# Optimization experiments

Measured on AMD Instinct MI355X. Metric: run time of the kernel, lower is better.

Reference implementation:

```python
"""Hybrid bidirectional encoder block (Hymba-style parallel head groups).

Each layer: RMSNorm -> ONE combined input projection whose columns are split
between (A) differential-attention heads with symmetric ALiBi and (B) a
bidirectional RG-LRU (Griffin) recurrent branch with a centred width-4
depthwise conv and a GeLU gate -> concat of both groups -> ONE output
projection -> residual; then RMSNorm -> SwiGLU FFN -> residual. One final RMSNorm.

Inputs : x_prompt (BATCH, SEQ, D_MODEL), x_sample (DEC_BATCH, DEC_SEQ, D_MODEL),
         per-layer weights stacked on a leading DEPTH axis.
Outputs: (y_prompt (BATCH, SEQ, D_MODEL), y_sample (DEC_BATCH, DEC_SEQ, D_MODEL)).
"""
import math
import jax, jax.numpy as jnp
from jax import lax

D_MODEL = 1024
BATCH = 16
SEQ = 2048
DEPTH = 1
DEC_BATCH = 8
DEC_SEQ = 4096

MIX_WIDTH = D_MODEL
ATT_WIDTH = MIX_WIDTH // 2
LRU_WIDTH = MIX_WIDTH - ATT_WIDTH
N_ATT_HEADS = 4
HEAD_DV = ATT_WIDTH // N_ATT_HEADS
HEAD_DK = HEAD_DV // 2
QK_WIDTH = N_ATT_HEADS * 2 * HEAD_DK
N_LRU_BLOCKS = 8
LRU_BLOCK = LRU_WIDTH // N_LRU_BLOCKS
CONV_W = 4
CONV_PAD_L = 2
RG_C = 8.0
D_FF = ((8 * D_MODEL // 3 + 255) // 256) * 256
IN_WIDTH = 2 * QK_WIDTH + ATT_WIDTH + 2 * LRU_WIDTH
Q_BLOCK = 128
NORM_EPS = 1e-6


def rmsnorm(x, g):
    xf = x.astype(jnp.float32)
    y = xf * lax.rsqrt(jnp.mean(xf * xf, axis=-1, keepdims=True) + NORM_EPS)
    return (y * g.astype(jnp.float32)).astype(x.dtype)


def alibi_slopes(n):
    return jnp.asarray([2.0 ** (-8.0 * (h + 1) / n) for h in range(n)], dtype=jnp.float32)


def diff_attention(q, k, v, lam):
    """q, k: (B,S,H,2,DK); v: (B,S,H,DV); lam: scalar. Bidirectional, ALiBi."""
    B, S = q.shape[0], q.shape[1]
    nb = S // Q_BLOCK
    scale = 1.0 / math.sqrt(HEAD_DK)
    slopes = alibi_slopes(N_ATT_HEADS)
    qb = q.reshape(B, nb, Q_BLOCK, N_ATT_HEADS, 2, HEAD_DK).transpose(1, 0, 2, 3, 4, 5)
    starts = jnp.arange(nb, dtype=jnp.int32) * Q_BLOCK
    kpos = jnp.arange(S, dtype=jnp.int32)

    def block(args):
        qblk, start = args
        s = jnp.einsum('bqhmd,bkhmd->bhmqk', qblk, k,
                       preferred_element_type=jnp.float32) * scale
        qpos = start + jnp.arange(Q_BLOCK, dtype=jnp.int32)
        dist = jnp.abs(qpos[:, None] - kpos[None, :]).astype(jnp.float32)
        s = s - slopes[None, :, None, None, None] * dist[None, None, None]
        p = jax.nn.softmax(s, axis=-1)
        w = p[:, :, 0] - lam * p[:, :, 1]
        return jnp.einsum('bhqk,bkhd->bqhd', w.astype(v.dtype), v)

    o = lax.map(block, (qb, starts))
    return o.transpose(1, 0, 2, 3, 4).reshape(B, S, N_ATT_HEADS, HEAD_DV)


def centred_dwconv(x, w, b):
    """x: (B,S,C); w: (CONV_W,C); output t sees x[t-2..t+1]."""
    S = x.shape[1]
    xp = jnp.pad(x, ((0, 0), (CONV_PAD_L, CONV_W - 1 - CONV_PAD_L), (0, 0)))
    out = xp[:, 0:S] * w[0]
    for j in range(1, CONV_W):
        out = out + xp[:, j:j + S] * w[j]
    return out + b


def _lin_combine(left, right):
    a1, b1 = left
    a2, b2 = right
    return a1 * a2, a2 * b1 + b2


def rg_lru(x, w_r, b_r, w_i, b_i, lam, reverse):
    """x: (B,S,W). h_t = a_t*h_{t-1} + sqrt(1-a_t^2)*(i_t*x_t), one direction."""
    B, S, W = x.shape
    xf = x.astype(jnp.float32)
    xb = xf.reshape(B, S, N_LRU_BLOCKS, LRU_BLOCK)
    r = jax.nn.sigmoid(jnp.einsum('bsnc,ncd->bsnd', xb, w_r.astype(jnp.float32)).reshape(B, S, W)
                       + b_r.astype(jnp.float32))
    i = jax.nn.sigmoid(jnp.einsum('bsnc,ncd->bsnd', xb, w_i.astype(jnp.float32)).reshape(B, S, W)
                       + b_i.astype(jnp.float32))
    log_a = -RG_C * r * jax.nn.softplus(-lam.astype(jnp.float32))
    a = jnp.exp(log_a)
    mult = jnp.sqrt(jnp.maximum(-jnp.expm1(2.0 * log_a), 1e-12))
    bterm = mult * (i * xf)
    _, h = lax.associative_scan(_lin_combine, (a, bterm), axis=1, reverse=reverse)
    return h


def encoder_layer(x, layer, norm_mix, w_in, conv_w, conv_b, w_rg, b_rg, w_ig, b_ig,
                  lru_lambda, lambda_q1, lambda_k1, lambda_q2, lambda_k2, subln_g,
                  w_out, norm_ffn, w_gate, w_up, w_down):
    B, S, _ = x.shape
    lam_init = 0.8 - 0.6 * math.exp(-0.3 * layer)
    h = rmsnorm(x, norm_mix)
    proj = h @ w_in
    q, k, v, xr, gate = jnp.split(
        proj, [QK_WIDTH, 2 * QK_WIDTH, 2 * QK_WIDTH + ATT_WIDTH,
               2 * QK_WIDTH + ATT_WIDTH + LRU_WIDTH], axis=-1)
    q = q.reshape(B, S, N_ATT_HEADS, 2, HEAD_DK)
    k = k.reshape(B, S, N_ATT_HEADS, 2, HEAD_DK)
    v = v.reshape(B, S, N_ATT_HEADS, HEAD_DV)
    f32 = jnp.float32
    lam = (jnp.exp(jnp.sum(lambda_q1.astype(f32) * lambda_k1.astype(f32)))
           - jnp.exp(jnp.sum(lambda_q2.astype(f32) * lambda_k2.astype(f32))) + lam_init)
    o = diff_attention(q, k, v, lam)
    o = rmsnorm(o, subln_g) * (1.0 - lam_init)
    o = o.reshape(B, S, ATT_WIDTH)
    xc = centred_dwconv(xr, conv_w, conv_b)
    hl = (rg_lru(xc, w_rg[0], b_rg[0], w_ig[0], b_ig[0], lru_lambda[0], False)
          + rg_lru(xc, w_rg[1], b_rg[1], w_ig[1], b_ig[1], lru_lambda[1], True))
    y_lru = hl.astype(x.dtype) * jax.nn.gelu(gate)
    x = x + jnp.concatenate([o.astype(x.dtype), y_lru], axis=-1) @ w_out
    h2 = rmsnorm(x, norm_ffn)
    x = x + (jax.nn.silu(h2 @ w_gate) * (h2 @ w_up)) @ w_down
    return x


def run_trunk(x, norm_mix, w_in, conv_w, conv_b, w_rg, b_rg, w_ig, b_ig, lru_lambda,
              lambda_q1, lambda_k1, lambda_q2, lambda_k2, subln_g, w_out, norm_ffn,
              w_gate, w_up, w_down, norm_final):
    for l in range(DEPTH):
        x = encoder_layer(x, l, norm_mix[l], w_in[l], conv_w[l], conv_b[l], w_rg[l], b_rg[l],
                          w_ig[l], b_ig[l], lru_lambda[l], lambda_q1[l], lambda_k1[l],
                          lambda_q2[l], lambda_k2[l], subln_g[l], w_out[l], norm_ffn[l],
                          w_gate[l], w_up[l], w_down[l])
    return rmsnorm(x, norm_final)


def setup_inputs(seed: int = 0) -> dict:
    key = jax.random.key(seed)
    ks = jax.random.split(key, 24)
    f32 = jnp.float32
    nrm = lambda k, shape, s: jax.random.normal(k, shape, f32) * s
    a8 = jax.random.uniform(ks[12], (DEPTH, 2, LRU_WIDTH), f32, 0.9, 0.999)
    a = a8 ** (1.0 / RG_C)
    lru_lambda = jnp.log(a) - jnp.log1p(-a)
    return {
        "x_prompt": nrm(ks[0], (BATCH, SEQ, D_MODEL), 1.0),
        "x_sample": nrm(ks[1], (DEC_BATCH, DEC_SEQ, D_MODEL), 1.0),
        "norm_mix": 1.0 + nrm(ks[2], (DEPTH, D_MODEL), 0.02),
        "w_in": nrm(ks[3], (DEPTH, D_MODEL, IN_WIDTH), D_MODEL ** -0.5),
        "conv_w": nrm(ks[4], (DEPTH, CONV_W, LRU_WIDTH), CONV_W ** -0.5),
        "conv_b": nrm(ks[5], (DEPTH, LRU_WIDTH), 0.02),
        "w_rg": nrm(ks[6], (DEPTH, 2, N_LRU_BLOCKS, LRU_BLOCK, LRU_BLOCK), LRU_BLOCK ** -0.5),
        "b_rg": nrm(ks[7], (DEPTH, 2, LRU_WIDTH), 0.02),
        "w_ig": nrm(ks[8], (DEPTH, 2, N_LRU_BLOCKS, LRU_BLOCK, LRU_BLOCK), LRU_BLOCK ** -0.5),
        "b_ig": nrm(ks[9], (DEPTH, 2, LRU_WIDTH), 0.02),
        "lru_lambda": lru_lambda,
        "lambda_q1": nrm(ks[10], (DEPTH, HEAD_DK), 0.1),
        "lambda_k1": nrm(ks[11], (DEPTH, HEAD_DK), 0.1),
        "lambda_q2": nrm(ks[13], (DEPTH, HEAD_DK), 0.1),
        "lambda_k2": nrm(ks[14], (DEPTH, HEAD_DK), 0.1),
        "subln_g": 1.0 + nrm(ks[15], (DEPTH, HEAD_DV), 0.02),
        "w_out": nrm(ks[16], (DEPTH, MIX_WIDTH, D_MODEL), MIX_WIDTH ** -0.5),
        "norm_ffn": 1.0 + nrm(ks[17], (DEPTH, D_MODEL), 0.02),
        "w_gate": nrm(ks[18], (DEPTH, D_MODEL, D_FF), D_MODEL ** -0.5),
        "w_up": nrm(ks[19], (DEPTH, D_MODEL, D_FF), D_MODEL ** -0.5),
        "w_down": nrm(ks[20], (DEPTH, D_FF, D_MODEL), D_FF ** -0.5),
        "norm_final": 1.0 + nrm(ks[21], (D_MODEL,), 0.02),
    }


def reference(x_prompt, x_sample, norm_mix, w_in, conv_w, conv_b, w_rg, b_rg, w_ig, b_ig,
              lru_lambda, lambda_q1, lambda_k1, lambda_q2, lambda_k2, subln_g, w_out,
              norm_ffn, w_gate, w_up, w_down, norm_final):
    y_prompt = run_trunk(x_prompt, norm_mix, w_in, conv_w, conv_b, w_rg, b_rg, w_ig, b_ig,
                         lru_lambda, lambda_q1, lambda_k1, lambda_q2, lambda_k2, subln_g,
                         w_out, norm_ffn, w_gate, w_up, w_down, norm_final)
    y_sample = run_trunk(x_sample, norm_mix, w_in, conv_w, conv_b, w_rg, b_rg, w_ig, b_ig,
                         lru_lambda, lambda_q1, lambda_k1, lambda_q2, lambda_k2, subln_g,
                         w_out, norm_ffn, w_gate, w_up, w_down, norm_final)
    return (y_prompt, y_sample)
```

## Files before the change

kernel.hip:

```cpp
#include <hip/hip_runtime.h>
#include <hip/hip_cooperative_groups.h>
#include <cstdio>
#include <cstdint>
namespace cg = cooperative_groups;

#define LAS __attribute__((address_space(3)))
typedef unsigned short bf16_t;
typedef short bf16x8 __attribute__((ext_vector_type(8)));
typedef short s16x4 __attribute__((ext_vector_type(4)));
typedef float f32x2 __attribute__((ext_vector_type(2)));
typedef float f32x4 __attribute__((ext_vector_type(4)));
typedef float f32x16 __attribute__((ext_vector_type(16)));
typedef unsigned u32x2 __attribute__((ext_vector_type(2)));
typedef unsigned u32x4 __attribute__((ext_vector_type(4)));

constexpr int DM = 1024, MTOK = 65536, NPROJ = 2560, DFF = 2816, NGU = 2 * DFF;
constexpr int PROMPT_ROWS = 32768, S_P = 2048, S_S = 4096;
constexpr int COL_Q = 0, COL_G = 512, COL_K = 1024, COL_V = 1536, COL_XR = 2048;
constexpr float EPS = 1e-6f;
constexpr float LOG2E = 1.4426950408889634f;
constexpr float QSCALE = 0.125f * LOG2E;
constexpr int NWAVES = 8, NTHREADS = 512;

constexpr size_t MiB = 1u << 20;
// ... 115 lines not shown
#define PG8_SB(b, h) ((4 + (b) * 2 + (h)) * HTB)
#define PG8_STAGE(bufoff, gbase, voff) do { _Pragma("unroll") for (int _i = 0; _i < 2; ++_i) \
        __builtin_amdgcn_global_load_lds((const unsigned*)((const char*)(gbase) + (voff)[_i]), (LAS unsigned*)(lds + (bufoff) + ldsw + _i * 8192), 16, 0, 0); } while (0)
#define PG8_LDA(dst, b, h) do { _Pragma("unroll") for (int m = 0; m < 4; ++m) _Pragma("unroll") for (int k = 0; k < 2; ++k) dst[m][k] = *(const LAS bf16x8*)(lds + PG8_SA(b, h) + aoff + m * 2048 + k * 1024); } while (0)
#define PG8_LDB(dst, b, h) do { _Pragma("unroll") for (int n = 0; n < 2; ++n) _Pragma("unroll") for (int k = 0; k < 2; ++k) dst[n][k] = *(const LAS bf16x8*)(lds + PG8_SB(b, h) + boff + n * 2048 + k * 1024); } while (0)
#define PG8_MMA(ai, bj, At, Bt) do { __builtin_amdgcn_s_setprio(1); _Pragma("unroll") for (int m = 0; m < 4; ++m) _Pragma("unroll") for (int n = 0; n < 2; ++n) _Pragma("unroll") for (int k = 0; k < 2; ++k) \
        acc[ai][bj][m][n] = __builtin_amdgcn_mfma_f32_16x16x32_bf16(Bt[n][k], At[m][k], acc[ai][bj][m][n], 0, 0, 0); __builtin_amdgcn_s_setprio(0); } while (0)
#define PG8_WAIT_V(n) asm volatile("s_waitcnt vmcnt(" #n ")" ::: "memory")
#define PG8_WAIT_L(n) asm volatile("s_waitcnt lgkmcnt(" #n ")" ::: "memory")
#define PG8_BAR __builtin_amdgcn_s_barrier()
#define PG8_SCHED __builtin_amdgcn_sched_barrier(0)
    Unit cur, nxt; int ui = 0;
    if (!S.next(0, cur)) return;
    f32x4 acc[2][2][4][2];
#pragma unroll
    for (int a = 0; a < 2; ++a)
#pragma unroll
        for (int b = 0; b < 2; ++b)
#pragma unroll
            for (int m = 0; m < 4; ++m)
#pragma unroll
                for (int n = 0; n < 2; ++n) acc[a][b][m][n] = (f32x4){0.f, 0.f, 0.f, 0.f};
    bf16x8 At[4][2], B0[2][2], B1[2][2];
    const char* cA = (const char*)g.A + (size_t)cur.pm * tstepA; const char* cB = (const char*)g.Bt + (size_t)cur.pn * tstepB;
    PG8_STAGE(PG8_SB(0, 0), cB, voffB); PG8_STAGE(PG8_SB(0, 1), cB + hstepB, voffB); PG8_STAGE(PG8_SA(0, 0), cA, voffA); PG8_STAGE(PG8_SA(0, 1), cA + hstepA, voffA);
    if (wr == 1) PG8_BAR;
    PG8_WAIT_V(2); PG8_BAR;
    PG8_STAGE(PG8_SB(1, 0), cB + kstep, voffB); PG8_STAGE(PG8_SA(1, 0), cA + kstep, voffA); PG8_STAGE(PG8_SB(1, 1), cB + hstepB + kstep, voffB);
    PG8_WAIT_V(6); PG8_BAR;
    for (;;) {
        const bool has_next = S.next(ui + 1, nxt);
        const char* nA = has_next ? (const char*)g.A + (size_t)nxt.pm * tstepA : cA; const char* nB = has_next ? (const char*)g.Bt + (size_t)nxt.pn * tstepB : cB;
        for (int t = 0; t < nt; t += 2) {
            const bool last = (t == nt - 2);
            const char* a1 = cA + (size_t)(t + 1) * kstep;
            const char* a2 = last ? nA : cA + (size_t)(t + 2) * kstep; const char* b2 = last ? nB : cB + (size_t)(t + 2) * kstep;
            const char* a3 = a2 + kstep; const char* b3 = b2 + kstep;
            PG8_LDB(B0, 0, 0); PG8_LDB(B1, 0, 1); PG8_SCHED; PG8_LDA(At, 0, 0); PG8_STAGE(PG8_SA(1, 1), a1 + hstepA, voffA);
            PG8_WAIT_V(8); PG8_WAIT_L(0); PG8_BAR; PG8_MMA(0, 0, At, B0); PG8_MMA(0, 1, At, B1); PG8_BAR; PG8_SCHED;
            PG8_LDA(At, 0, 1); PG8_STAGE(PG8_SB(0, 0), b2, voffB); PG8_STAGE(PG8_SB(0, 1), b2 + hstepB, voffB); PG8_STAGE(PG8_SA(0, 0), a2, voffA);
            PG8_WAIT_V(8); PG8_WAIT_L(0); PG8_BAR; PG8_MMA(1, 0, At, B0); PG8_MMA(1, 1, At, B1); PG8_BAR; PG8_SCHED;
            PG8_LDB(B0, 1, 0); PG8_LDB(B1, 1, 1); PG8_SCHED; PG8_LDA(At, 1, 0); PG8_STAGE(PG8_SA(0, 1), a2 + hstepA, voffA);
            PG8_WAIT_V(8); PG8_WAIT_L(0); PG8_BAR; PG8_MMA(0, 0, At, B0); PG8_MMA(0, 1, At, B1); PG8_BAR; PG8_SCHED;
            PG8_LDA(At, 1, 1); PG8_STAGE(PG8_SB(1, 0), b3, voffB); PG8_STAGE(PG8_SB(1, 1), b3 + hstepB, voffB); PG8_STAGE(PG8_SA(1, 0), a3, voffA);
            PG8_WAIT_V(8); PG8_WAIT_L(0); PG8_BAR; PG8_MMA(1, 0, At, B0); PG8_MMA(1, 1, At, B1); PG8_BAR; PG8_SCHED;
        }
        if (wr == 0) PG8_BAR;
        E(acc, cur, wr, wc, fr, fq);
        if (!has_next) break;
#pragma unroll
        for (int a = 0; a < 2; ++a)
#pragma unroll
            for (int b = 0; b < 2; ++b)
#pragma unroll
                for (int m = 0; m < 4; ++m)
#pragma unroll
                    for (int n = 0; n < 2; ++n) acc[a][b][m][n] = (f32x4){0.f, 0.f, 0.f, 0.f};
        cur = nxt; cA = nA; cB = nB; ++ui;
        if (wr == 1) PG8_BAR;
    }
    PG8_WAIT_V(0);
    PG8_BAR;
#undef PG8_SA
#undef PG8_SB
#undef PG8_STAGE
#undef PG8_LDA
#undef PG8_LDB
#undef PG8_MMA
#undef PG8_WAIT_V
#undef PG8_WAIT_L
#undef PG8_BAR
#undef PG8_SCHED
}
}

namespace att {
constexpr int PITCH = NPROJ, QBLK = 32, KVBLK = 64;
constexpr int SHM_V = KVBLK * 128 * 2, SHM_K = KVBLK * 64 * 2, OFF_K = 2 * SHM_V, OFF_WS = OFF_K + 2 * SHM_K;
constexpr float THR = 8.f;
#define KSWZ64(row, cb) ((row) * 128 + ((cb) ^ ((((row) >> 1) & 7) << 4)))
#define SBAR() __builtin_amdgcn_sched_barrier(0)
__device__ __forceinline__ int crow(int r, int hi) { return (r & 3) + 8 * (r >> 2) + 4 * hi; }

__device__ __forceinline__ void partialSM(f32x16& p0, f32x16& p1, float& m_reg, float& alpha, float mp, float dj0) {
#pragma unroll
    for (int r = 0; r < 16; ++r) { const float c = (float)((r & 3) + 8 * (r >> 2));
        p0[r] = __builtin_fmaf(-mp, __builtin_fabsf(dj0 + c), p0[r]); p1[r] = __builtin_fmaf(-mp, __builtin_fabsf(dj0 + (c + 32.f)), p1[r]); }
    float pmax = p0[0];
#pragma unroll
    for (int r = 1; r < 16; ++r) pmax = fmaxf(pmax, p0[r]);
#pragma unroll
    for (int r = 0; r < 16; ++r) pmax = fmaxf(pmax, p1[r]);
    { auto rr = __builtin_amdgcn_permlane32_swap(__float_as_uint(pmax), __float_as_uint(pmax), false, false);
      pmax = fmaxf(__uint_as_float(rr[0]), __uint_as_float(rr[1])); }
    float mn;
    if (__builtin_expect(__all(pmax - m_reg <= THR), 1)) { mn = m_reg; alpha = 1.f; }
    else { mn = fmaxf(m_reg, pmax); alpha = __builtin_amdgcn_exp2f(m_reg - mn); m_reg = mn; }
#pragma unroll
    for (int r = 0; r < 16; ++r) { p0[r] -= mn; p1[r] -= mn; }
#pragma unroll
    for (int r = 0; r < 16; ++r) p0[r] = __builtin_amdgcn_exp2f(p0[r]);
}
__device__ __forceinline__ void finishSM(f32x16& p0, f32x16& p1, float alpha, float& l_reg, bf16x8& pa0, bf16x8& pa1, bf16x8& pa2, bf16x8& pa3) {
#pragma unroll
    for (int r = 0; r < 16; ++r) p1[r] = __builtin_amdgcn_exp2f(p1[r]);
    float ps = 0;
#pragma unroll
    for (int r = 0; r < 16; ++r) ps += p0[r];
#pragma unroll
    for (int r = 0; r < 16; ++r) ps += p1[r];
    { auto rr = __builtin_amdgcn_permlane32_swap(__float_as_uint(ps), __float_as_uint(ps), false, false);
      ps = __uint_as_float(rr[0]) + __uint_as_float(rr[1]); }
    l_reg = l_reg * alpha + ps;
#define PK4(P, BASE, OUT) do { unsigned a0 = cvt_pk_bf16(P[BASE + 0], P[BASE + 1]), a1 = cvt_pk_bf16(P[BASE + 2], P[BASE + 3]);   \
    unsigned b0 = cvt_pk_bf16(P[BASE + 4], P[BASE + 5]), b1 = cvt_pk_bf16(P[BASE + 6], P[BASE + 7]);                              \
    auto r0 = __builtin_amdgcn_permlane32_swap(a0, b0, false, false); auto r1 = __builtin_amdgcn_permlane32_swap(a1, b1, false, false); \
    u32x4 w = {r0[0], r1[0], r0[1], r1[1]}; OUT = *reinterpret_cast<bf16x8*>(&w); } while (0)
    PK4(p0, 0, pa0); PK4(p0, 8, pa1); PK4(p1, 0, pa2); PK4(p1, 8, pa3);
#undef PK4
}
__device__ __forceinline__ void qkt(f32x16& p0, f32x16& p1, const char* Ks, const bf16x8* qr, int r32, int hi) {
    p0 = f32x16{}; p1 = f32x16{};
#pragma unroll
    for (int d0 = 0; d0 < 4; ++d0) { const int cb = d0 * 32 + hi * 16;
        const bf16x8 b0 = *reinterpret_cast<const bf16x8*>(Ks + KSWZ64(r32, cb));
        const bf16x8 b1 = *reinterpret_cast<const bf16x8*>(Ks + KSWZ64(32 + r32, cb));
        p0 = __builtin_amdgcn_mfma_f32_32x32x16_bf16(b0, qr[d0], p0, 0, 0, 0);
        p1 = __builtin_amdgcn_mfma_f32_32x32x16_bf16(b1, qr[d0], p1, 0, 0, 0); }
}
__device__ __forceinline__ int v_st(int k, int c) { const int kk = (k & ~0xC) | ((k & 4) << 1) | ((k & 8) >> 1); return ((kk >> 3) * 4 + (c >> 5)) * 512 + ((kk & 7) * 32 + (c & 31)) * 2; }
__device__ __forceinline__ int v_rd_base(int lane) { return ((lane & 3) << 3) | (((lane >> 2) & 3) << 6) | (((lane >> 4) & 1) << 5) | (((lane >> 5) & 1) << 8); }
constexpr int v_rd_off(int d0, int ks, int half) { return d0 * 512 + ks * 4096 + half * 2048; }
template <int OFF> __device__ __forceinline__ s16x4 tr_read(int vb) {
    s16x4 r; asm volatile("ds_read_b64_tr_b16 %0, %1 offset:%2" : "=&v"(r) : "v"(vb), "i"(OFF) : "memory"); return r;
}
template <int D0> __device__ __forceinline__ void pv_one(f32x16& od, int vb, bf16x8 pa0, bf16x8 pa1, bf16x8 pa2, bf16x8 pa3) {
    const s16x4 l0 = tr_read<v_rd_off(D0, 0, 0)>(vb), h0 = tr_read<v_rd_off(D0, 0, 1)>(vb), l1 = tr_read<v_rd_off(D0, 1, 0)>(vb), h1 = tr_read<v_rd_off(D0, 1, 1)>(vb);
    const s16x4 l2 = tr_read<v_rd_off(D0, 2, 0)>(vb), h2 = tr_read<v_rd_off(D0, 2, 1)>(vb), l3 = tr_read<v_rd_off(D0, 3, 0)>(vb), h3 = tr_read<v_rd_off(D0, 3, 1)>(vb);
    asm volatile("s_waitcnt lgkmcnt(0)" ::: "memory"); SBAR();
#define PK(L, H) (bf16x8){L[0], L[1], L[2], L[3], H[0], H[1], H[2], H[3]}
    od = __builtin_amdgcn_mfma_f32_32x32x16_bf16(pa0, PK(l0, h0), od, 0, 0, 0);
    od = __builtin_amdgcn_mfma_f32_32x32x16_bf16(pa1, PK(l1, h1), od, 0, 0, 0);
    od = __builtin_amdgcn_mfma_f32_32x32x16_bf16(pa2, PK(l2, h2), od, 0, 0, 0);
    od = __builtin_amdgcn_mfma_f32_32x32x16_bf16(pa3, PK(l3, h3), od, 0, 0, 0);
#undef PK
}
__device__ __forceinline__ void pv_d0(f32x16* o, int vb, bf16x8 pa0, bf16x8 pa1, bf16x8 pa2, bf16x8 pa3) {
    pv_one<0>(o[0], vb, pa0, pa1, pa2, pa3); pv_one<1>(o[1], vb, pa0, pa1, pa2, pa3); pv_one<2>(o[2], vb, pa0, pa1, pa2, pa3); pv_one<3>(o[3], vb, pa0, pa1, pa2, pa3);
}

template <int PASS>
__device__ __forceinline__ void attn_pass(const bf16_t* __restrict__ Qb, const bf16_t* __restrict__ Kh, const bf16_t* __restrict__ Vh, int NT, int t0, int ipos0, float mp,
                                          float lam, const float* __restrict__ subg, float* stash, bf16_t* Ob, int opitch, char* lds) {
    int tid = threadIdx.x; asm volatile("" : "+v"(tid));
    const int wid = tid >> 6, lane = tid & 63, r32 = lane & 31, hi = lane >> 5;
    char* V_lds = lds; char* K_lds = lds + OFF_K;
    float* ws = (float*)(lds + OFF_WS) + wid * 64; float* li_l = ws; float* al_l = ws + 32;
    float m_reg = -1e30f, l_reg = 0; f32x16 o[4] = {}; bf16x8 qr[4];
    const bf16_t* Qw = Qb + (long)(wid * QBLK + r32) * PITCH + hi * 8;
#pragma unroll
    for (int d0 = 0; d0 < 4; ++d0) qr[d0] = *reinterpret_cast<const bf16x8*>(Qw + d0 * 16);
    const int sr = tid >> 4, sc = (tid & 15) * 8, vst0 = v_st(sr, sc), vst1 = v_st(32 + sr, sc);
    const int kr = tid >> 3, kc = (tid & 7) * 8, kst = KSWZ64(kr, kc * 2);
    const int vb0 = (int)(uintptr_t)V_lds + v_rd_base(lane);
    const int ipos = ipos0 + wid * QBLK + r32;
    struct { bf16x8 vs0, vs1, ks0; } sr_[2];
#define TJ(j) ((t0 + (j)) & (NT - 1))
#define DJ0(j) ((float)(TJ(j) * KVBLK + 4 * hi - ipos))
#define SLOAD(i, j) do { const long k0_ = (long)TJ(j) * KVBLK; sr_[i].vs0 = *reinterpret_cast<const bf16x8*>(&Vh[(k0_ + sr) * PITCH + sc]); \
    sr_[i].vs1 = *reinterpret_cast<const bf16x8*>(&Vh[(k0_ + 32 + sr) * PITCH + sc]); sr_[i].ks0 = *reinterpret_cast<const bf16x8*>(&Kh[(k0_ + kr) * PITCH + kc]); } while (0)
#define SWRITE(b, i) do { *(bf16x8*)(V_lds + (b) * SHM_V + vst0) = sr_[i].vs0; *(bf16x8*)(V_lds + (b) * SHM_V + vst1) = sr_[i].vs1; \
    *(bf16x8*)(K_lds + (b) * SHM_K + kst) = sr_[i].ks0; } while (0)
#define SWAIT() asm volatile("s_waitcnt vmcnt(3)" ::: "memory")
#define RESC(a) do { if (__any((a) < 1.f)) { if (hi == 0) al_l[r32] = (a); asm volatile("s_waitcnt lgkmcnt(0)" ::: "memory"); \
    _Pragma("unroll") for (int d = 0; d < 4; ++d) _Pragma("unroll") for (int r = 0; r < 16; ++r) o[d][r] *= al_l[crow(r, hi)]; } } while (0)
    f32x16 pA0, pA1, pB0, pB1; float alA, alB; bf16x8 pa0, pa1, pa2, pa3;
    constexpr int SE = 0, SO = 1;
    SLOAD(SE, 0); asm volatile("s_waitcnt vmcnt(0)" ::: "memory"); SWRITE(0, SE); __syncthreads();
    qkt(pA0, pA1, K_lds, qr, r32, hi); partialSM(pA0, pA1, m_reg, alA, mp, DJ0(0));
    SLOAD(SO, 1); if (2 < NT) SLOAD(SE, 2);
    SWAIT(); SWRITE(1, SO); __syncthreads();
    for (int j = 1; j + 1 < NT; j += 2) {
        SBAR(); qkt(pB0, pB1, K_lds + SHM_K, qr, r32, hi);
        finishSM(pA0, pA1, alA, l_reg, pa0, pa1, pa2, pa3); SBAR();
        SLOAD(SO, j + 2); SBAR();
        pv_d0(o, vb0, pa0, pa1, pa2, pa3); partialSM(pB0, pB1, m_reg, alB, mp, DJ0(j));
        __syncthreads(); SWAIT(); SWRITE(0, SE);
        RESC(alB); __syncthreads();
        SBAR(); qkt(pA0, pA1, K_lds, qr, r32, hi);
        finishSM(pB0, pB1, alB, l_reg, pa0, pa1, pa2, pa3); SBAR();
        if (j + 3 < NT) SLOAD(SE, j + 3); SBAR();
        pv_d0(o, vb0 + SHM_V, pa0, pa1, pa2, pa3); partialSM(pA0, pA1, m_reg, alA, mp, DJ0(j + 1));
        __syncthreads(); SWAIT(); SWRITE(1, SO);
        RESC(alA); __syncthreads();
    }
    SBAR(); qkt(pB0, pB1, K_lds + SHM_K, qr, r32, hi);
    finishSM(pA0, pA1, alA, l_reg, pa0, pa1, pa2, pa3); SBAR();
    pv_d0(o, vb0, pa0, pa1, pa2, pa3); partialSM(pB0, pB1, m_reg, alB, mp, DJ0(NT - 1));
    __syncthreads(); RESC(alB);
    finishSM(pB0, pB1, alB, l_reg, pa0, pa1, pa2, pa3); SBAR();
    pv_d0(o, vb0 + SHM_V, pa0, pa1, pa2, pa3);
    if (hi == 0) li_l[r32] = l_reg; asm volatile("s_waitcnt lgkmcnt(0)" ::: "memory");
    float rli[16];
#pragma unroll
    for (int r = 0; r < 16; ++r) rli[r] = __builtin_amdgcn_rcpf(li_l[crow(r, hi)]);
    float* st = stash + (long)(wid * QBLK) * 128 + r32;
    if (PASS == 0) {
#pragma unroll
        for (int r = 0; r < 16; ++r) { const int orow = crow(r, hi);
#pragma unroll
            for (int d0 = 0; d0 < 4; ++d0) st[orow * 128 + d0 * 32] = o[d0][r] * rli[r]; }
    } else {
        float g8[4];
#pragma unroll
        for (int d0 = 0; d0 < 4; ++d0) g8[d0] = 0.8f * subg[d0 * 32 + r32];
        bf16_t* Ow = Ob + (long)(wid * QBLK) * opitch + r32;
#pragma unroll
        for (int r = 0; r < 16; ++r) { const int orow = crow(r, hi); float ss = 0.f;
#pragma unroll
            for (int d0 = 0; d0 < 4; ++d0) { const float dl = st[orow * 128 + d0 * 32] - lam * (o[d0][r] * rli[r]); o[d0][r] = dl; ss += dl * dl; }
            ss += __shfl_xor(ss, 1); ss += __shfl_xor(ss, 2); ss += __shfl_xor(ss, 4); ss += __shfl_xor(ss, 8); ss += __shfl_xor(ss, 16);
            const float rn = __builtin_amdgcn_rsqf(ss * (1.0f / 128.0f) + EPS);
#pragma unroll
            for (int d0 = 0; d0 < 4; ++d0) Ow[(long)orow * opitch + d0 * 32] = (bf16_t)(cvt_pk_bf16(o[d0][r] * rn * g8[d0], 0.f) & 0xffffu); }
    }
    asm volatile("s_waitcnt vmcnt(0) lgkmcnt(0)" ::: "memory");
    __syncthreads();
#undef TJ
#undef DJ0
#undef SLOAD
#undef SWRITE
#undef SWAIT
#undef RESC
}
}

namespace lru {
constexpr int T = 128, PITCH = NPROJ;
constexpr int OFF_XC = 0, OFF_G = 16384, OFF_CAR = OFF_G + T * 128 * 4, OFF_CIN = OFF_CAR + 16 * 64 * 8;
__device__ __forceinline__ int crow(int r, int hi) { return (r & 3) + 8 * (r >> 2) + 4 * hi; }
__device__ __forceinline__ float gelu_tanh(float x) { const float u = 0.7978845608028654f * (x + 0.044715f * x * x * x); return x * fast_sigmoid(2.0f * u); }

template <int DIR, bool DRY = false>
__device__ __forceinline__ void lru_dir(bf16_t* proj, bf16_t* hf, long R0, int S, int n, const float* __restrict__ conv_w, const float* __restrict__ conv_b,
                                        const float* __restrict__ w_rg, const float* __restrict__ b_rg, const float* __restrict__ w_ig, const float* __restrict__ b_ig,
                                        const float* __restrict__ lam, char* lds) {
    int tid = threadIdx.x; asm volatile("" : "+v"(tid));
    const int wid = tid >> 6, lane = tid & 63, r32 = lane & 31, hi = lane >> 5;
    const int cp = tid & 31, tsub = tid >> 5, c0 = 2 * cp;
    float* G = (float*)(lds + OFF_G); f32x2* CAR = (f32x2*)(lds + OFF_CAR); float* CIN = (float*)(lds + OFF_CIN);
    float cw[4][2], cb[2], k1[2];
#pragma unroll
    for (int e = 0; e < 2; ++e) { const int ch = n * 64 + c0 + e;
#pragma unroll
        for (int j = 0; j < 4; ++j) cw[j][e] = conv_w[j * 512 + ch];
        cb[e] = conv_b[ch];
        const float sp = log1pf(expf(-lam[DIR * 512 + ch]));
        k1[e] = -8.0f * sp * LOG2E; }
    const int ct = wid & 3, gtype = ct >> 1, dcol = (ct & 1) * 32 + r32;
    const float* Wg = (gtype ? w_ig : w_rg) + (size_t)(DIR * 8 + n) * 64 * 64;
    const float gbias = (gtype ? b_ig : b_rg)[DIR * 512 + n * 64 + dcol];
    bf16x8 bfr[4];
#pragma unroll
    for (int ks = 0; ks < 4; ++ks) { float wv[8];
#pragma unroll
        for (int j = 0; j < 8; ++j) wv[j] = Wg[(ks * 16 + 8 * hi + j) * 64 + dcol];
        u32x4 w; w.x = cvt_pk_bf16(wv[0], wv[1]); w.y = cvt_pk_bf16(wv[2], wv[3]); w.z = cvt_pk_bf16(wv[4], wv[5]); w.w = cvt_pk_bf16(wv[6], wv[7]);
        bfr[ks] = *reinterpret_cast<bf16x8*>(&w); }
    if (tid < 128) CIN[tid] = 0.f;
    __syncthreads();
    const int NC = S / T;
    unsigned xn_[11], hfn_[8], gtn_[8];
#define LRU_PREFETCH(ci_) do { const int ck_ = DIR ? (NC - 1 - (ci_)) : (ci_); const int tq_ = ck_ * T + 8 * tsub; \
        _Pragma("unroll") for (int k = 0; k < 11; ++k) { const int tb = tq_ - 2 + k; xn_[k] = 0u; \
            if (tb >= 0 && tb < S) xn_[k] = *(const unsigned*)(proj + (R0 + tb) * PITCH + COL_XR + n * 64 + c0); } \
        if (DIR) { _Pragma("unroll") for (int k = 0; k < 8; ++k) { const long row_ = R0 + tq_ + k; \
            hfn_[k] = *(const unsigned*)(hf + row_ * 512 + n * 64 + c0); gtn_[k] = *(const unsigned*)(proj + row_ * PITCH + COL_G + n * 64 + c0); } } } while (0)
    LRU_PREFETCH(0);
    for (int ci = 0; ci < NC; ++ci) {
        const int ck = DIR ? (NC - 1 - ci) : ci, t0 = ck * T, par = ci & 1;
        float xin[11][2]; unsigned hfv[8], gtv[8];
#pragma unroll
        for (int k = 0; k < 11; ++k) { xin[k][0] = bf16lo(xn_[k]); xin[k][1] = bf16hi(xn_[k]); }
#pragma unroll
        for (int k = 0; k < 8; ++k) { hfv[k] = hfn_[k]; gtv[k] = gtn_[k]; }
        if (ci + 1 < NC) LRU_PREFETCH(ci + 1);
        float xc[8][2];
#pragma unroll
        for (int k = 0; k < 8; ++k)
#pragma unroll
            for (int e = 0; e < 2; ++e) xc[k][e] = cb[e] + cw[0][e] * xin[k][e] + cw[1][e] * xin[k + 1][e] + cw[2][e] * xin[k + 2][e] + cw[3][e] * xin[k + 3][e];
#pragma unroll
        for (int k = 0; k < 8; ++k) { const int tl = 8 * tsub + k;
            *(unsigned*)(lds + OFF_XC + tl * 128 + ((((c0 >> 3) ^ ((tl >> 1) & 7))) << 4) + (c0 & 7) * 2) = cvt_pk_bf16(xc[k][0], xc[k][1]); }
        __syncthreads();
#pragma unroll
        for (int rt2 = 0; rt2 < 2; ++rt2) { const int rt = (wid >> 2) * 2 + rt2; f32x16 acc = {};
#pragma unroll
            for (int ks = 0; ks < 4; ++ks) { const int row = rt * 32 + r32, cbb = ks * 32 + hi * 16;
                const bf16x8 a = *reinterpret_cast<const bf16x8*>(lds + OFF_XC + row * 128 + (cbb ^ (((row >> 1) & 7) << 4)));
                acc = __builtin_amdgcn_mfma_f32_32x32x16_bf16(a, bfr[ks], acc, 0, 0, 0); }
#pragma unroll
            for (int r = 0; r < 16; ++r) G[(rt * 32 + crow(r, hi)) * 128 + ct * 32 + r32] = fast_sigmoid(acc[r] + gbias); }
        __syncthreads();
        float av[8][2], bv[8][2];
#pragma unroll
        for (int k = 0; k < 8; ++k) { const int tl = 8 * tsub + k; const f32x2 rg = *(const f32x2*)&G[tl * 128 + c0], ig = *(const f32x2*)&G[tl * 128 + 64 + c0];
#pragma unroll
            for (int e = 0; e < 2; ++e) { const float l2a = rg[e] * k1[e]; av[k][e] = __builtin_amdgcn_exp2f(l2a);
                const float x = l2a * (2.0f * 0.6931471805599453f);
                float q = 1.0f + x * (1.0f / 6.0f); q = 1.0f + x * 0.2f * q; q = 1.0f + x * 0.25f * q; q = 1.0f + x * (1.0f / 3.0f) * q; q = 1.0f + x * 0.5f * q;
                const float m2 = fmaxf(-x * q, 1e-12f);
                bv[k][e] = __builtin_amdgcn_sqrtf(m2) * ig[e] * xc[k][e]; } }
        float A[2] = {1.f, 1.f}, Hh[2] = {0.f, 0.f};
#pragma unroll
        for (int kk = 0; kk < 8; ++kk) { const int k = DIR ? 7 - kk : kk;
#pragma unroll
            for (int e = 0; e < 2; ++e) { Hh[e] = av[k][e] * Hh[e] + bv[k][e]; A[e] *= av[k][e]; } }
        CAR[tsub * 64 + c0] = (f32x2){A[0], Hh[0]}; CAR[tsub * 64 + c0 + 1] = (f32x2){A[1], Hh[1]};
        __syncthreads();
        float h[2] = {CIN[par * 64 + c0], CIN[par * 64 + c0 + 1]};
        if (DIR == 0) { for (int s = 0; s < tsub; ++s) { const f32x2 q0 = CAR[s * 64 + c0], q1 = CAR[s * 64 + c0 + 1]; h[0] = q0[0] * h[0] + q0[1]; h[1] = q1[0] * h[1] + q1[1]; } }
        else { for (int s = 15; s > tsub; --s) { const f32x2 q0 = CAR[s * 64 + c0], q1 = CAR[s * 64 + c0 + 1]; h[0] = q0[0] * h[0] + q0[1]; h[1] = q1[0] * h[1] + q1[1]; } }
#pragma unroll
        for (int kk = 0; kk < 8; ++kk) { const int k = DIR ? 7 - kk : kk; const long row = R0 + t0 + 8 * tsub + k;
            h[0] = av[k][0] * h[0] + bv[k][0]; h[1] = av[k][1] * h[1] + bv[k][1];
            if (DIR == 0) { *(unsigned*)(hf + row * 512 + n * 64 + c0) = cvt_pk_bf16(h[0], h[1]); }
            else { const unsigned hv = hfv[k]; unsigned* gp = (unsigned*)(proj + row * PITCH + COL_G + n * 64 + c0); const unsigned gv = gtv[k]; if (DRY) gp = (unsigned*)(hf + row * 512 + n * 64 + c0);
                const float y0 = (bf16lo(hv) + h[0]) * gelu_tanh(bf16lo(gv)), y1 = (bf16hi(hv) + h[1]) * gelu_tanh(bf16hi(gv));
                *gp = cvt_pk_bf16(y0, y1); } }
        if (tsub == (DIR ? 0 : 15)) { CIN[(par ^ 1) * 64 + c0] = h[0]; CIN[(par ^ 1) * 64 + c0 + 1] = h[1]; }
    }
#undef LRU_PREFETCH
    asm volatile("s_waitcnt vmcnt(0) lgkmcnt(0)" ::: "memory");
    __syncthreads();
}
}

typedef __attribute__((address_space(1))) unsigned gu32;
#define RLX_AGENT __ATOMIC_RELAXED, __HIP_MEMORY_SCOPE_AGENT
constexpr int LDSCTL_OFF = 131072, MISC_OFF = LDSCTL_OFF + 320;
constexpr int CW_BAR = 4096, CW_QUEUE = 8192;
#define XB_TMO      128
#define XB_XCNT(j)  (256  + 64 * (j))
#define XB_XSUB(j)  (1280 + 64 * (j))
#define XB_XGEN(j)  (2304 + 64 * (j))
#define XB_TOP      3328
#define XB_TOPGEN   3392
#define XCD_BAR_WORDS 3456
#define XB_SPIN_CAP (1u << 22)
__device__ __forceinline__ unsigned xb_ld(unsigned* p)              { return __hip_atomic_load(p, __ATOMIC_RELAXED, __HIP_MEMORY_SCOPE_AGENT); }
__device__ __forceinline__ unsigned xb_add(unsigned* p, unsigned v) { return __hip_atomic_fetch_add(p, v, __ATOMIC_RELAXED, __HIP_MEMORY_SCOPE_AGENT); }
__device__ __forceinline__ unsigned xb_xcc_id() { return (unsigned)__builtin_amdgcn_s_getreg((3 << 11) | 20) & 0xFu; }
#define XB_SPIN(cond, bar) do { unsigned _sp = 0; while (cond) { __builtin_amdgcn_s_sleep(1); \
    if ((++_sp & 255u) == 0u) { if (xb_ld(&(bar)[XB_TMO])) break; if (_sp > XB_SPIN_CAP) { atomicAdd(&(bar)[XB_TMO], 1u); break; } } } } while (0)
struct XcdBarrier { unsigned* bar; unsigned x; volatile LAS unsigned* st; };
__device__ __forceinline__ XcdBarrier xcd_barrier_post(unsigned* bar, volatile LAS unsigned* st) {
    XcdBarrier b; b.bar = bar; b.x = xb_xcc_id(); b.st = st;
    if (threadIdx.x == 0) (void)xb_add(&bar[XB_XCNT(b.x)], 1u);
    return b;
}
__device__ __forceinline__ void xcd_barrier_complete(unsigned* bar, unsigned x, unsigned& nloc, unsigned& nx) {
    const unsigned G = gridDim.x * gridDim.y * gridDim.z;
    unsigned sum, cnt, mine, sp = 0u;
    for (;;) {
        sum = 0u; cnt = 0u; mine = 0u;
#pragma unroll
        for (unsigned j = 0; j < 16; ++j) { const unsigned c = xb_ld(&bar[XB_XCNT(j)]); sum += c; cnt += (c > 0u) ? 1u : 0u; mine = (j == x) ? c : mine; }
        if (sum == G) break;
        __builtin_amdgcn_s_sleep(1);
        if ((++sp & 255u) == 0u) { if (xb_ld(&bar[XB_TMO])) break; if (sp > XB_SPIN_CAP) { atomicAdd(&bar[XB_TMO], 1u); break; } }
    }
    nloc = mine > 0u ? mine : 1u; nx = cnt > 0u ? cnt : 1u;
}
__device__ __forceinline__ void xcd_barrier(const XcdBarrier& b) {
    asm volatile("s_waitcnt vmcnt(0)" ::: "memory");
    __syncthreads();
    if (threadIdx.x == 0) {
        unsigned* bar = b.bar;
        __builtin_amdgcn_s_waitcnt(0);
        unsigned nloc = b.st[0], nx = b.st[1];
        if (nloc == 0u) { xcd_barrier_complete(bar, b.x, nloc, nx); b.st[0] = nloc; b.st[1] = nx; }
        const unsigned old = xb_add(&bar[XB_XSUB(b.x)], 1u);
        const unsigned gen = old / nloc;
        if (old + 1u == (gen + 1u) * nloc) {
            __builtin_amdgcn_fence(__ATOMIC_RELEASE, "agent");
            asm volatile("s_waitcnt vmcnt(0)" ::: "memory");
            const unsigned og = xb_add(&bar[XB_TOP], 1u);
            const unsigned tg = og / nx;
            if (og + 1u == (tg + 1u) * nx) xb_add(&bar[XB_TOPGEN], 1u);
            else XB_SPIN(xb_ld(&bar[XB_TOPGEN]) == tg, bar);
            __builtin_amdgcn_fence(__ATOMIC_ACQUIRE, "agent");
            xb_add(&bar[XB_XGEN(b.x)], 1u);
            asm volatile("s_waitcnt vmcnt(0)" ::: "memory");
        } else {
// ... 184 lines not shown
```

Measured before the change: 2.860 ms.

## Fold ALiBi bias and running max into QK^T accumulator init; simplify LRU math

The attention QK^T MFMA accumulators are now pre-initialised with the ALiBi bias minus the running max. Key tiles wholly before or after the diagonal use a linear bias with no abs, and the online-softmax max is tracked as a relative offset, which removes the per-element subtract from the softmax path. The LRU prefetch replaces per-element bounds checks with clamped loads, and sqrt(1-a^2) is computed directly via fma rather than a series expansion of -expm1(2·log a). The wave id is made scalar with readfirstlane. The direct 1-a^2 form can lose precision when a is close to 1.

```diff
diff --git a/kernel.hip b/kernel.hip
--- a/kernel.hip
+++ b/kernel.hip
@@ -221,22 +221,34 @@
 #define SBAR() __builtin_amdgcn_sched_barrier(0)
 __device__ __forceinline__ int crow(int r, int hi) { return (r & 3) + 8 * (r >> 2) + 4 * hi; }
 
-__device__ __forceinline__ void partialSM(f32x16& p0, f32x16& p1, float& m_reg, float& alpha, float mp, float dj0) {
-#pragma unroll
-    for (int r = 0; r < 16; ++r) { const float c = (float)((r & 3) + 8 * (r >> 2));
-        p0[r] = __builtin_fmaf(-mp, __builtin_fabsf(dj0 + c), p0[r]); p1[r] = __builtin_fmaf(-mp, __builtin_fabsf(dj0 + (c + 32.f)), p1[r]); }
-    float pmax = p0[0];
-#pragma unroll
-    for (int r = 1; r < 16; ++r) pmax = fmaxf(pmax, p0[r]);
-#pragma unroll
-    for (int r = 0; r < 16; ++r) pmax = fmaxf(pmax, p1[r]);
-    { auto rr = __builtin_amdgcn_permlane32_swap(__float_as_uint(pmax), __float_as_uint(pmax), false, false);
-      pmax = fmaxf(__uint_as_float(rr[0]), __uint_as_float(rr[1])); }
-    float mn;
-    if (__builtin_expect(__all(pmax - m_reg <= THR), 1)) { mn = m_reg; alpha = 1.f; }
-    else { mn = fmaxf(m_reg, pmax); alpha = __builtin_amdgcn_exp2f(m_reg - mn); m_reg = mn; }
-#pragma unroll
-    for (int r = 0; r < 16; ++r) { p0[r] -= mn; p1[r] -= mn; }
+__device__ __forceinline__ void cinit(f32x16& c0, f32x16& c1, int kind, float mp, float dj0, float mhat) {
+    if (kind == 1) {
+#pragma unroll
+        for (int r = 0; r < 16; ++r) { const float c = (float)((r & 3) + 8 * (r >> 2));
+            c0[r] = __builtin_fmaf(-mp, __builtin_fabsf(dj0 + c), -mhat); c1[r] = __builtin_fmaf(-mp, __builtin_fabsf(dj0 + (c + 32.f)), -mhat); }
+    } else {
+        const float smp = kind == 0 ? mp : -mp, B = __builtin_fmaf(smp, dj0, -mhat);
+#pragma unroll
+        for (int r = 0; r < 16; ++r) { const float c = (float)((r & 3) + 8 * (r >> 2));
+            c0[r] = __builtin_fmaf(smp, c, B); c1[r] = __builtin_fmaf(smp, c + 32.f, B); }
+    }
+}
+#define MX3(a, b, c) __builtin_fmaxf(__builtin_fmaxf((a), (b)), (c))
+template <bool FIRST>
+__device__ __forceinline__ void partialSM(f32x16& p0, f32x16& p1, float& mhat, float& alpha) {
+    float a = MX3(p0[0], p0[1], p1[0]), b = MX3(p0[2], p0[3], p1[1]); a = MX3(a, p1[2], p1[3]);
+#pragma unroll
+    for (int r = 4; r < 16; r += 4) { a = MX3(a, p0[r], p0[r + 1]); b = MX3(b, p0[r + 2], p0[r + 3]); a = MX3(a, p1[r], p1[r + 1]); b = MX3(b, p1[r + 2], p1[r + 3]); }
+    float rm = __builtin_fmaxf(a, b);
+    { auto rr = __builtin_amdgcn_permlane32_swap(__float_as_uint(rm), __float_as_uint(rm), false, false);
+      rm = __builtin_fmaxf(__uint_as_float(rr[0]), __uint_as_float(rr[1])); }
+    alpha = 1.f;
+    if (FIRST || __builtin_expect(__any(rm > THR), 0)) {
+        const float dl = FIRST ? rm : __builtin_fmaxf(rm, 0.f); mhat += dl;
+#pragma unroll
+        for (int r = 0; r < 16; ++r) { p0[r] -= dl; p1[r] -= dl; }
+        alpha = FIRST ? 1.f : __builtin_amdgcn_exp2f(-dl);
+    }
 #pragma unroll
     for (int r = 0; r < 16; ++r) p0[r] = __builtin_amdgcn_exp2f(p0[r]);
 }
@@ -259,7 +271,6 @@
 #undef PK4
 }
 __device__ __forceinline__ void qkt(f32x16& p0, f32x16& p1, const char* Ks, const bf16x8* qr, int r32, int hi) {
-    p0 = f32x16{}; p1 = f32x16{};
 #pragma unroll
     for (int d0 = 0; d0 < 4; ++d0) { const int cb = d0 * 32 + hi * 16;
         const bf16x8 b0 = *reinterpret_cast<const bf16x8*>(Ks + KSWZ64(r32, cb));
@@ -292,10 +303,10 @@
 __device__ __forceinline__ void attn_pass(const bf16_t* __restrict__ Qb, const bf16_t* __restrict__ Kh, const bf16_t* __restrict__ Vh, int NT, int t0, int ipos0, float mp,
                                           float lam, const float* __restrict__ subg, float* stash, bf16_t* Ob, int opitch, char* lds) {
     int tid = threadIdx.x; asm volatile("" : "+v"(tid));
-    const int wid = tid >> 6, lane = tid & 63, r32 = lane & 31, hi = lane >> 5;
+    const int wid = __builtin_amdgcn_readfirstlane(tid >> 6), lane = tid & 63, r32 = lane & 31, hi = lane >> 5;
     char* V_lds = lds; char* K_lds = lds + OFF_K;
     float* ws = (float*)(lds + OFF_WS) + wid * 64; float* li_l = ws; float* al_l = ws + 32;
-    float m_reg = -1e30f, l_reg = 0; f32x16 o[4] = {}; bf16x8 qr[4];
+    float mhat = 0.f, l_reg = 0; f32x16 o[4] = {}; bf16x8 qr[4];
     const bf16_t* Qw = Qb + (long)(wid * QBLK + r32) * PITCH + hi * 8;
 #pragma unroll
     for (int d0 = 0; d0 < 4; ++d0) qr[d0] = *reinterpret_cast<const bf16x8*>(Qw + d0 * 16);
@@ -303,9 +314,11 @@
     const int kr = tid >> 3, kc = (tid & 7) * 8, kst = KSWZ64(kr, kc * 2);
     const int vb0 = (int)(uintptr_t)V_lds + v_rd_base(lane);
     const int ipos = ipos0 + wid * QBLK + r32;
+    const int tdiag = (ipos0 >> 6) + (wid >> 1);
     struct { bf16x8 vs0, vs1, ks0; } sr_[2];
 #define TJ(j) ((t0 + (j)) & (NT - 1))
 #define DJ0(j) ((float)(TJ(j) * KVBLK + 4 * hi - ipos))
+#define CINIT(P0, P1, j) do { const int tj_ = TJ(j); cinit(P0, P1, tj_ == tdiag ? 1 : (tj_ < tdiag ? 0 : 2), mp, (float)(tj_ * KVBLK + 4 * hi - ipos), mhat); } while (0)
 #define SLOAD(i, j) do { const long k0_ = (long)TJ(j) * KVBLK; sr_[i].vs0 = *reinterpret_cast<const bf16x8*>(&Vh[(k0_ + sr) * PITCH + sc]); \
     sr_[i].vs1 = *reinterpret_cast<const bf16x8*>(&Vh[(k0_ + 32 + sr) * PITCH + sc]); sr_[i].ks0 = *reinterpret_cast<const bf16x8*>(&Kh[(k0_ + kr) * PITCH + kc]); } while (0)
 #define SWRITE(b, i) do { *(bf16x8*)(V_lds + (b) * SHM_V + vst0) = sr_[i].vs0; *(bf16x8*)(V_lds + (b) * SHM_V + vst1) = sr_[i].vs1; \
@@ -316,26 +329,26 @@
     f32x16 pA0, pA1, pB0, pB1; float alA, alB; bf16x8 pa0, pa1, pa2, pa3;
     constexpr int SE = 0, SO = 1;
     SLOAD(SE, 0); asm volatile("s_waitcnt vmcnt(0)" ::: "memory"); SWRITE(0, SE); __syncthreads();
-    qkt(pA0, pA1, K_lds, qr, r32, hi); partialSM(pA0, pA1, m_reg, alA, mp, DJ0(0));
+    CINIT(pA0, pA1, 0); qkt(pA0, pA1, K_lds, qr, r32, hi); partialSM<true>(pA0, pA1, mhat, alA);
     SLOAD(SO, 1); if (2 < NT) SLOAD(SE, 2);
     SWAIT(); SWRITE(1, SO); __syncthreads();
     for (int j = 1; j + 1 < NT; j += 2) {
-        SBAR(); qkt(pB0, pB1, K_lds + SHM_K, qr, r32, hi);
+        SBAR(); CINIT(pB0, pB1, j); qkt(pB0, pB1, K_lds + SHM_K, qr, r32, hi);
         finishSM(pA0, pA1, alA, l_reg, pa0, pa1, pa2, pa3); SBAR();
         SLOAD(SO, j + 2); SBAR();
-        pv_d0(o, vb0, pa0, pa1, pa2, pa3); partialSM(pB0, pB1, m_reg, alB, mp, DJ0(j));
+        pv_d0(o, vb0, pa0, pa1, pa2, pa3); partialSM<false>(pB0, pB1, mhat, alB);
         __syncthreads(); SWAIT(); SWRITE(0, SE);
         RESC(alB); __syncthreads();
-        SBAR(); qkt(pA0, pA1, K_lds, qr, r32, hi);
+        SBAR(); CINIT(pA0, pA1, j + 1); qkt(pA0, pA1, K_lds, qr, r32, hi);
         finishSM(pB0, pB1, alB, l_reg, pa0, pa1, pa2, pa3); SBAR();
         if (j + 3 < NT) SLOAD(SE, j + 3); SBAR();
-        pv_d0(o, vb0 + SHM_V, pa0, pa1, pa2, pa3); partialSM(pA0, pA1, m_reg, alA, mp, DJ0(j + 1));
+        pv_d0(o, vb0 + SHM_V, pa0, pa1, pa2, pa3); partialSM<false>(pA0, pA1, mhat, alA);
         __syncthreads(); SWAIT(); SWRITE(1, SO);
         RESC(alA); __syncthreads();
     }
-    SBAR(); qkt(pB0, pB1, K_lds + SHM_K, qr, r32, hi);
+    SBAR(); CINIT(pB0, pB1, NT - 1); qkt(pB0, pB1, K_lds + SHM_K, qr, r32, hi);
     finishSM(pA0, pA1, alA, l_reg, pa0, pa1, pa2, pa3); SBAR();
-    pv_d0(o, vb0, pa0, pa1, pa2, pa3); partialSM(pB0, pB1, m_reg, alB, mp, DJ0(NT - 1));
+    pv_d0(o, vb0, pa0, pa1, pa2, pa3); partialSM<false>(pB0, pB1, mhat, alB);
     __syncthreads(); RESC(alB);
     finishSM(pB0, pB1, alB, l_reg, pa0, pa1, pa2, pa3); SBAR();
     pv_d0(o, vb0 + SHM_V, pa0, pa1, pa2, pa3);
@@ -367,6 +380,7 @@
     __syncthreads();
 #undef TJ
 #undef DJ0
+#undef CINIT
 #undef SLOAD
 #undef SWRITE
 #undef SWAIT
@@ -411,8 +425,11 @@
     const int NC = S / T;
     unsigned xn_[11], hfn_[8], gtn_[8];
 #define LRU_PREFETCH(ci_) do { const int ck_ = DIR ? (NC - 1 - (ci_)) : (ci_); const int tq_ = ck_ * T + 8 * tsub; \
-        _Pragma("unroll") for (int k = 0; k < 11; ++k) { const int tb = tq_ - 2 + k; xn_[k] = 0u; \
-            if (tb >= 0 && tb < S) xn_[k] = *(const unsigned*)(proj + (R0 + tb) * PITCH + COL_XR + n * 64 + c0); } \
+        const bf16_t* xp_ = proj + (R0 + tq_) * PITCH + COL_XR + n * 64 + c0; \
+        _Pragma("unroll") for (int k = 2; k < 10; ++k) xn_[k] = *(const unsigned*)(xp_ + (long)(k - 2) * PITCH); \
+        { const int lo2 = tq_ - 2 < 0 ? 0 : tq_ - 2, lo1 = tq_ - 1 < 0 ? 0 : tq_ - 1, hi8 = tq_ + 8 >= S ? S - 1 : tq_ + 8; \
+          const unsigned a_ = *(const unsigned*)(xp_ + (long)(lo2 - tq_) * PITCH), b_ = *(const unsigned*)(xp_ + (long)(lo1 - tq_) * PITCH), c_ = *(const unsigned*)(xp_ + (long)(hi8 - tq_) * PITCH); \
+          xn_[0] = tq_ - 2 < 0 ? 0u : a_; xn_[1] = tq_ - 1 < 0 ? 0u : b_; xn_[10] = tq_ + 8 >= S ? 0u : c_; } \
         if (DIR) { _Pragma("unroll") for (int k = 0; k < 8; ++k) { const long row_ = R0 + tq_ + k; \
             hfn_[k] = *(const unsigned*)(hf + row_ * 512 + n * 64 + c0); gtn_[k] = *(const unsigned*)(proj + row_ * PITCH + COL_G + n * 64 + c0); } } } while (0)
     LRU_PREFETCH(0);
@@ -447,9 +464,7 @@
         for (int k = 0; k < 8; ++k) { const int tl = 8 * tsub + k; const f32x2 rg = *(const f32x2*)&G[tl * 128 + c0], ig = *(const f32x2*)&G[tl * 128 + 64 + c0];
 #pragma unroll
             for (int e = 0; e < 2; ++e) { const float l2a = rg[e] * k1[e]; av[k][e] = __builtin_amdgcn_exp2f(l2a);
-                const float x = l2a * (2.0f * 0.6931471805599453f);
-                float q = 1.0f + x * (1.0f / 6.0f); q = 1.0f + x * 0.2f * q; q = 1.0f + x * 0.25f * q; q = 1.0f + x * (1.0f / 3.0f) * q; q = 1.0f + x * 0.5f * q;
-                const float m2 = fmaxf(-x * q, 1e-12f);
+                const float m2 = fmaxf(__builtin_fmaf(-av[k][e], av[k][e], 1.0f), 1e-12f);
                 bv[k][e] = __builtin_amdgcn_sqrtf(m2) * ig[e] * xc[k][e]; } }
         float A[2] = {1.f, 1.f}, Hh[2] = {0.f, 0.f};
 #pragma unroll
```

After: 2.782 ms. 2.7% less time.
